# Performance work log

Hardware: AMD Instinct MI355X
Metric: run time of the kernel (lower is better)

Reference implementation:

```python
"""Two layers of a chunk-causal hybrid streaming-encoder trunk.

Each layer is one sandwich-normalised mixer sub-layer:
    h = RMSNorm_pre(x)
    z = h @ W_in   (one combined projection; columns partitioned among all mixers)
    A: banded chunk attention (own chunk + 8 previous chunks of 64 frames) with a
       learned per-head relative-position bias indexed by clipped distance,
       times a SiLU gate path
    B: short gated conv  B * dwconv3_causal(C * h_b), times a SiLU gate path
    C: chunked gMLP spatial gating  u * (W_s LN(v) + b) over 128-frame chunks,
       W_s lower-triangular per channel group, times a SiLU gate path
    each branch -> D_MODEL via its own projection, merged by per-channel sigmoid
    gates computed from h, then one output projection W_out
    x <- x + RMSNorm_post(merged @ W_out)
Input  x: (BATCH, SEQ, D_MODEL) float32; per-layer parameters stacked over DEPTH.
Output: (BATCH, SEQ, D_MODEL).
"""
import jax, jax.numpy as jnp
from jax import lax
import numpy as np

D_MODEL = 2048
BATCH = 8
SEQ = 2048
DEPTH = 2

CHUNK = 64
N_PREV_CHUNKS = 8
BAND = (N_PREV_CHUNKS + 1) * CHUNK

D_ATT = D_MODEL // 2
N_HEADS_A = 16
HEAD_DIM_A = D_ATT // N_HEADS_A
MAX_REL = 256
N_REL = CHUNK + MAX_REL

D_CONV = D_MODEL // 2
CONV_WIDTH = 3

D_SGU = D_MODEL // 2
SGU_CHUNK = 128
N_GROUPS_C = 8
GROUP_CH = D_SGU // N_GROUPS_C

N_BRANCH = 3
EPS = 1e-6
NEG_INF = -1e30

SPLIT_SIZES = (D_ATT, D_ATT, D_ATT, D_ATT,
               D_CONV, D_CONV, D_CONV, D_CONV,
               D_SGU, D_SGU, D_SGU,
               N_BRANCH * D_MODEL)
IN_COLS = sum(SPLIT_SIZES)


def _rms_norm(x, g):
    xf = x.astype(jnp.float32)
    r = lax.rsqrt(jnp.mean(xf * xf, axis=-1, keepdims=True) + EPS)
    return (xf * r * g.astype(jnp.float32)).astype(x.dtype)


def _layer_norm(x, g, b):
    xf = x.astype(jnp.float32)
    mu = jnp.mean(xf, axis=-1, keepdims=True)
    var = jnp.mean(jnp.square(xf - mu), axis=-1, keepdims=True)
    y = (xf - mu) * lax.rsqrt(var + EPS) * g.astype(jnp.float32) + b.astype(jnp.float32)
    return y.astype(x.dtype)


def _band_bias(rel_bias):
    q_idx = jnp.arange(CHUNK)[:, None]
    k_idx = jnp.arange(BAND)[None, :]
    dist = q_idx + N_PREV_CHUNKS * CHUNK - k_idx
    idx = jnp.clip(dist, -(CHUNK - 1), MAX_REL) + (CHUNK - 1)
    return rel_bias[:, idx].astype(jnp.float32)


def _chunk_band_attention(q, k, v, rel_bias):
    b, s, h, dh = q.shape
    n_chunks = s // CHUNK
    pad = N_PREV_CHUNKS * CHUNK
    kp = jnp.pad(k, ((0, 0), (pad, 0), (0, 0), (0, 0)))
    vp = jnp.pad(v, ((0, 0), (pad, 0), (0, 0), (0, 0)))
    qc = q.reshape(b, n_chunks, CHUNK, h, dh).transpose(1, 0, 2, 3, 4)
    bias = _band_bias(rel_bias)
    scale = HEAD_DIM_A ** -0.5
    k_off = jnp.arange(BAND)

    def one_chunk(args):
        c, qb = args
        start = c * CHUNK
        kb = lax.dynamic_slice_in_dim(kp, start, BAND, axis=1)
        vb = lax.dynamic_slice_in_dim(vp, start, BAND, axis=1)
        sc = jnp.einsum('bqhd,bkhd->bhqk', qb, kb).astype(jnp.float32) * scale + bias
        valid = (start - pad + k_off) >= 0
        sc = jnp.where(valid[None, None, None, :], sc, NEG_INF)
        p = jax.nn.softmax(sc, axis=-1).astype(vb.dtype)
        return jnp.einsum('bhqk,bkhd->bqhd', p, vb)

    out = lax.map(one_chunk, (jnp.arange(n_chunks), qc))
    return out.transpose(1, 0, 2, 3, 4).reshape(b, s, h * dh)


def _causal_dwconv(x, w):
    return lax.conv_general_dilated(
        x, w[:, None, :].astype(x.dtype), window_strides=(1,),
        padding=[(CONV_WIDTH - 1, 0)], dimension_numbers=('NWC', 'WIO', 'NWC'),
        feature_group_count=x.shape[-1])


def _spatial_gating(u, v, ln_g, ln_b, sp_w, sp_b):
    b, s, _ = v.shape
    vn = _layer_norm(v, ln_g, ln_b)
    vg = vn.reshape(b, s // SGU_CHUNK, SGU_CHUNK, N_GROUPS_C, GROUP_CH)
    mask = jnp.tril(jnp.ones((SGU_CHUNK, SGU_CHUNK), dtype=sp_w.dtype))
    mixed = jnp.einsum('gts,bnsgc->bntgc', sp_w * mask, vg)
    mixed = mixed + sp_b.T[None, None, :, :, None]
    return u * mixed.reshape(b, s, D_SGU)


def _layer(x, pre_g, w_in, rel_bias, conv_w, ln_g, ln_b, sp_w, sp_b,
           w_a, w_b, w_c, w_out, post_g):
    b, s, _ = x.shape
    h = _rms_norm(x, pre_g)
    z = h @ w_in
    points = [int(p) for p in np.cumsum(SPLIT_SIZES)[:-1]]
    (q, k, v, g_a, gate_bb, gate_cc, h_b, g_b,
     u, v_c, g_c, m) = jnp.split(z, points, axis=-1)

    heads = lambda t: t.reshape(b, s, N_HEADS_A, HEAD_DIM_A)
    o_a = _chunk_band_attention(heads(q), heads(k), heads(v), rel_bias)
    y_a = (o_a * jax.nn.silu(g_a)) @ w_a

    o_b = gate_bb * _causal_dwconv(gate_cc * h_b, conv_w)
    y_b = (o_b * jax.nn.silu(g_b)) @ w_b

    o_c = _spatial_gating(jax.nn.gelu(u), jax.nn.gelu(v_c), ln_g, ln_b, sp_w, sp_b)
    y_c = (o_c * jax.nn.silu(g_c)) @ w_c

    gts = jax.nn.sigmoid(m.astype(jnp.float32)).astype(x.dtype)
    gt_a, gt_b, gt_c = jnp.split(gts, N_BRANCH, axis=-1)
    merged = gt_a * y_a + gt_b * y_b + gt_c * y_c
    y = merged @ w_out
    return x + _rms_norm(y, post_g)


def setup_inputs(seed: int = 0) -> dict:
    key = jax.random.key(seed)
    ks = jax.random.split(key, 16)
    L = DEPTH
    nrm = lambda k, shape, sc: jax.random.normal(k, shape, jnp.float32) * sc
    return {
        "x": nrm(ks[0], (BATCH, SEQ, D_MODEL), 1.0),
        "pre_norm": 1.0 + nrm(ks[1], (L, D_MODEL), 0.02),
        "w_in": nrm(ks[2], (L, D_MODEL, IN_COLS), D_MODEL ** -0.5),
        "rel_bias": nrm(ks[3], (L, N_HEADS_A, N_REL), 0.2),
        "conv_w": nrm(ks[4], (L, CONV_WIDTH, D_CONV), 0.5),
        "sgu_ln_g": 1.0 + nrm(ks[5], (L, D_SGU), 0.02),
        "sgu_ln_b": nrm(ks[6], (L, D_SGU), 0.02),
        "spatial_w": nrm(ks[7], (L, N_GROUPS_C, SGU_CHUNK, SGU_CHUNK), SGU_CHUNK ** -0.5),
        "spatial_b": 1.0 + nrm(ks[8], (L, N_GROUPS_C, SGU_CHUNK), 0.1),
        "w_branch_a": nrm(ks[9], (L, D_ATT, D_MODEL), D_ATT ** -0.5),
        "w_branch_b": nrm(ks[10], (L, D_CONV, D_MODEL), D_CONV ** -0.5),
        "w_branch_c": nrm(ks[11], (L, D_SGU, D_MODEL), D_SGU ** -0.5),
        "w_out": nrm(ks[12], (L, D_MODEL, D_MODEL), D_MODEL ** -0.5),
        "post_norm": 1.0 + nrm(ks[13], (L, D_MODEL), 0.02),
    }


def reference(x, pre_norm, w_in, rel_bias, conv_w, sgu_ln_g, sgu_ln_b,
              spatial_w, spatial_b, w_branch_a, w_branch_b, w_branch_c,
              w_out, post_norm):
    for i in range(DEPTH):
        x = _layer(x, pre_norm[i], w_in[i], rel_bias[i], conv_w[i],
                   sgu_ln_g[i], sgu_ln_b[i], spatial_w[i], spatial_b[i],
                   w_branch_a[i], w_branch_b[i], w_branch_c[i],
                   w_out[i], post_norm[i])
    return x
```

## Files before the change

### kernel.hip

```cpp
#include <hip/hip_runtime.h>
#include <hip/hip_cooperative_groups.h>
#include <cstdio>
#include <cstdint>
namespace cg = cooperative_groups;

#define LAS __attribute__((address_space(3)))
typedef unsigned short bf16_t;
typedef short bf16x8 __attribute__((ext_vector_type(8)));
typedef float f32x4 __attribute__((ext_vector_type(4)));
typedef float f32x2 __attribute__((ext_vector_type(2)));
typedef float f32x16 __attribute__((ext_vector_type(16)));
typedef unsigned u32x4 __attribute__((ext_vector_type(4)));
typedef unsigned u32x2 __attribute__((ext_vector_type(2)));
typedef __bf16 bf16x2_t __attribute__((ext_vector_type(2)));

#ifndef MK_N_LAUNCHES
#define MK_N_LAUNCHES 1
#endif

constexpr int MT = 16384;
constexpr int SEQ = 2048;
constexpr int DM = 2048;
constexpr int NIN = 17408;
constexpr int DH = 1024;
constexpr int NREL = 320;
constexpr int PT = MT + 64;
constexpr float LOG2E = 1.4426950408889634f;
constexpr float QSCALE = 0.125f * LOG2E;
constexpr float EPSN = 1e-6f;

constexpr size_t MiB = 1u << 20;
constexpr size_t WS_WIN = 2 * MiB;
constexpr size_t WS_WBR = 138 * MiB;
constexpr size_t WS_WOUT = 162 * MiB;
constexpr size_t WS_H = 178 * MiB;
constexpr size_t WS_SEG = 242 * MiB;
constexpr size_t WS_GATES = 594 * MiB;
constexpr size_t WS_O = 786 * MiB;
constexpr size_t WS_SGUW = 882 * MiB;
constexpr size_t WS_VT = 884 * MiB;
constexpr size_t WS_VCT = 918 * MiB;
constexpr size_t WS_END = 952 * MiB;
constexpr size_t SEGB = 32 * MiB;
constexpr size_t WS_MERGED32 = WS_SEG;
constexpr size_t WS_MERGED16 = WS_SEG + 4 * SEGB;
constexpr size_t WS_Y = WS_SEG + 6 * SEGB;

constexpr int LDS_BYTES = 163840;

__device__ __forceinline__ unsigned pk2(float lo, float hi) { f32x2 v = {lo, hi}; bf16x2_t b = __builtin_convertvector(v, bf16x2_t); return __builtin_bit_cast(unsigned, b); }
__device__ __forceinline__ float bflo(unsigned u) { return __uint_as_float(u << 16); }
__device__ __forceinline__ float bfhi(unsigned u) { return __uint_as_float(u & 0xffff0000u); }
__device__ __forceinline__ float fast_sigmoid(float w) { return __builtin_amdgcn_rcpf(1.0f + __builtin_amdgcn_exp2f(-w * LOG2E)); }
__device__ __forceinline__ float wave_sum(float v) {
#pragma unroll
    for (int o = 1; o < 64; o <<= 1) v += __shfl_xor(v, o);
    return v;
}
#define MFMA32(a, b, c) __builtin_amdgcn_mfma_f32_32x32x16_bf16((a), (b), (c), 0, 0, 0)

namespace pg8 {
constexpr int BM = 256, BK = 64, HALF = 128, HTB = HALF * BK * 2, STAGE_BYTES = 8 * HTB, NXCD = 8, WGM = 8;
__device__ __forceinline__ int lds_byte(int r, int c) { const int st = (r >> 4) * 2 + (c >> 5), rr = r & 15, cc = c & 31, ob = rr * 64 + cc * 2; return st * 1024 + (ob ^ (((ob >> 9) & 1) << 5)); }
__device__ __forceinline__ void stage_rc(int b, int& R, int& C) { const int st = b / 1024, sb = b % 1024, swz = sb ^ (((sb >> 9) & 1) << 5); R = (st >> 1) * 16 + swz / 64; C = (st & 1) * 32 + (swz % 64) / 2; }
__device__ __forceinline__ int perm32(int rho) { const int n = rho >> 4, i = rho & 15; return 8 * (i >> 2) + 4 * n + (i & 3); }

struct Unit { int pm, pn, z; };
struct Gemm { const bf16_t* A; const bf16_t* Bt; int M, N, K; size_t zA, zB; };

template <int NZ> struct TileOrder {
    int nM, nN, nwg, G, c;
    __device__ void init(int M, int N, int G_, int c_) { nM = M / BM; nN = N / BM; nwg = nM * nN; G = G_; c = c_; }
    __device__ bool next(int i, Unit& u) const {
// ... 29 lines not shown
            for (int bj = 0; bj < 2; ++bj) {
                const f32x4 a0 = acc[ai][bj][m][0], a1 = acc[ai][bj][m][1];
                const f32x2 p0 = act2<MODE>((f32x2){a0[0], a0[1]}, sc), p1 = act2<MODE>((f32x2){a0[2], a0[3]}, sc);
                const f32x2 p2 = act2<MODE>((f32x2){a1[0], a1[1]}, sc), p3 = act2<MODE>((f32x2){a1[2], a1[3]}, sc);
                u32x4 w; w.x = pk2(p0.x, p0.y); w.y = pk2(p1.x, p1.y); w.z = pk2(p2.x, p2.y); w.w = pk2(p3.x, p3.y);
                if constexpr (!TR) {
                    *(u32x4*)(base + (size_t)row * ldc + col0 + bj * HALF) = w;
                } else {
                    bf16_t* tp = base + (size_t)(col0 + bj * HALF) * PT + row;
                    tp[0 * (size_t)PT] = (bf16_t)(w.x & 0xffffu); tp[1 * (size_t)PT] = (bf16_t)(w.x >> 16);
                    tp[2 * (size_t)PT] = (bf16_t)(w.y & 0xffffu); tp[3 * (size_t)PT] = (bf16_t)(w.y >> 16);
                    tp[4 * (size_t)PT] = (bf16_t)(w.z & 0xffffu); tp[5 * (size_t)PT] = (bf16_t)(w.z >> 16);
                    tp[6 * (size_t)PT] = (bf16_t)(w.w & 0xffffu); tp[7 * (size_t)PT] = (bf16_t)(w.w >> 16);
                }
            }
        }
}
struct EpiIn {
    static constexpr bool PERM = true;
    unsigned char* seg;
    bf16_t* gates;
    bf16_t* vt; bf16_t* vct;
    __device__ __forceinline__ bool reset(const Unit&) const { return true; }
    __device__ __forceinline__ void operator()(const f32x4 (&acc)[2][2][4][2], const Unit& u, int wr, int wc, int fr, int fq) const {
        const int colt = u.pn * BM;
        const int row0 = u.pm * BM + wr * 64 + fr;
        const int lc = wc * 32 + 8 * fq;
        if (colt >= 11 * DH) { epi_in_tile<3, false>(acc, gates, 3 * DM, row0, colt - 11 * DH + lc, 1.f); return; }
        const int s = colt >> 10; const int col0 = (colt & 1023) + lc;
        bf16_t* base = (bf16_t*)(seg + (size_t)s * SEGB);
        if (s == 3 || s == 7 || s == 10) epi_in_tile<1, false>(acc, base, DH, row0, col0, 1.f);
        else if (s == 8) epi_in_tile<2, false>(acc, base, DH, row0, col0, 1.f);
        else if (s == 9) epi_in_tile<2, true>(acc, vct, 0, row0, col0, 1.f);
        else if (s == 2) epi_in_tile<0, true>(acc, vt, 0, row0, col0, 1.f);
        else epi_in_tile<0, false>(acc, base, DH, row0, col0, s == 0 ? QSCALE : 1.f);
    }
};

struct EpiPlain {
    static constexpr bool PERM = true;
    bf16_t* O; int ldc;
    __device__ __forceinline__ bool reset(const Unit&) const { return true; }
    __device__ __forceinline__ void operator()(const f32x4 (&acc)[2][2][4][2], const Unit& u, int wr, int wc, int fr, int fq) const {
        const int row0 = u.pm * BM + wr * 64 + fr, col0 = u.pn * BM + wc * 32 + 8 * fq;
#pragma unroll
        for (int ai = 0; ai < 2; ++ai)
#pragma unroll
            for (int m = 0; m < 4; ++m) { bf16_t* rowp = O + (size_t)(row0 + ai * HALF + m * 16) * ldc + col0;
#pragma unroll
                for (int bj = 0; bj < 2; ++bj) { const f32x4 v0 = acc[ai][bj][m][0], v1 = acc[ai][bj][m][1];
                    u32x4 w; w.x = pk2(v0[0], v0[1]); w.y = pk2(v0[2], v0[3]); w.z = pk2(v1[0], v1[1]); w.w = pk2(v1[2], v1[3]);
                    *(u32x4*)(rowp + bj * HALF) = w; } }
    }
};

struct EpiMerge {
    static constexpr bool PERM = true;
    const bf16_t* __restrict__ gates; bf16_t* __restrict__ out;
    __device__ __forceinline__ bool reset(const Unit& u) const { return u.z == 2; }
    __device__ __forceinline__ void operator()(f32x4 (&acc)[2][2][4][2], const Unit& u, int wr, int wc, int fr, int fq) const {
        const int row0 = u.pm * BM + wr * 64 + fr, col0 = u.pn * BM + wc * 32 + 8 * fq;
        const int z = u.z;
        const bf16_t* gz = gates + (size_t)row0 * (3 * DM) + z * DM + col0;
        if (z < 2) {
#pragma unroll
            for (int ai = 0; ai < 2; ++ai) {
                u32x4 gn[4][2], gd[4][2];
#pragma unroll
                for (int m = 0; m < 4; ++m)
#pragma unroll
                    for (int bj = 0; bj < 2; ++bj) { const bf16_t* p = gz + (size_t)(ai * HALF + m * 16) * (3 * DM) + bj * HALF; gn[m][bj] = *(const u32x4*)p; gd[m][bj] = *(const u32x4*)(p + DM); }
#pragma unroll
                for (int m = 0; m < 4; ++m)
#pragma unroll
                    for (int bj = 0; bj < 2; ++bj) {
                        const u32x4 a = gn[m][bj], d = gd[m][bj];
                        f32x4& v0 = acc[ai][bj][m][0]; f32x4& v1 = acc[ai][bj][m][1];
                        v0[0] *= bflo(a.x) * __builtin_amdgcn_rcpf(bflo(d.x)); v0[1] *= bfhi(a.x) * __builtin_amdgcn_rcpf(bfhi(d.x));
                        v0[2] *= bflo(a.y) * __builtin_amdgcn_rcpf(bflo(d.y)); v0[3] *= bfhi(a.y) * __builtin_amdgcn_rcpf(bfhi(d.y));
                        v1[0] *= bflo(a.z) * __builtin_amdgcn_rcpf(bflo(d.z)); v1[1] *= bfhi(a.z) * __builtin_amdgcn_rcpf(bfhi(d.z));
                        v1[2] *= bflo(a.w) * __builtin_amdgcn_rcpf(bflo(d.w)); v1[3] *= bfhi(a.w) * __builtin_amdgcn_rcpf(bfhi(d.w));
                    }
// ... 1 lines not shown
        } else {
#pragma unroll
            for (int ai = 0; ai < 2; ++ai) {
                u32x4 gn[4][2];
#pragma unroll
                for (int m = 0; m < 4; ++m)
#pragma unroll
                    for (int bj = 0; bj < 2; ++bj) gn[m][bj] = *(const u32x4*)(gz + (size_t)(ai * HALF + m * 16) * (3 * DM) + bj * HALF);
#pragma unroll
                for (int m = 0; m < 4; ++m)
#pragma unroll
                    for (int bj = 0; bj < 2; ++bj) {
                        const u32x4 a = gn[m][bj];
                        const f32x4 v0 = acc[ai][bj][m][0], v1 = acc[ai][bj][m][1];
                        u32x4 w; w.x = pk2(v0[0] * bflo(a.x), v0[1] * bfhi(a.x)); w.y = pk2(v0[2] * bflo(a.y), v0[3] * bfhi(a.y));
                        w.z = pk2(v1[0] * bflo(a.z), v1[1] * bfhi(a.z)); w.w = pk2(v1[2] * bflo(a.w), v1[3] * bfhi(a.w));
                        *(u32x4*)(out + (size_t)(row0 + ai * HALF + m * 16) * DM + col0 + bj * HALF) = w;
                    }
            }
        }
    }
};

template <class Epi, class Sched, bool ALIGN_EPI>
__device__ __forceinline__ void gemm_phase(LAS unsigned char* lds, const Gemm g, const Sched& S, const Epi& E) {
    const int tid = threadIdx.x, wid = __builtin_amdgcn_readfirstlane(tid >> 6), lane = tid & 63, wr = wid >> 2, wc = wid & 3, fr = lane & 15, fq = lane >> 4;
    const int K = g.K, nt = K / BK;
    unsigned voffA[2], voffB[2];
#pragma unroll
    for (int i = 0; i < 2; ++i) { int R, C; stage_rc(tid * 16 + i * 8192, R, C); const int Rb = Epi::PERM ? ((R & ~31) + perm32(R & 31)) : R;
        voffA[i] = (unsigned)(R * K + C) * 2u; voffB[i] = (unsigned)(Rb * K + C) * 2u; }
    const size_t kstep = (size_t)(BK * 2);
    const size_t hstep = (size_t)HALF * K * 2;
    const size_t tstep = 2 * hstep;
    const unsigned ldsw = (unsigned)wid * 1024u;
    const int aoff = lds_byte(wr * 64 + fr, fq * 8), boff = lds_byte(wc * 32 + fr, fq * 8);
#define PG8_SA(b, h) (((b) * 2 + (h)) * HTB)
#define PG8_SB(b, h) ((4 + (b) * 2 + (h)) * HTB)
#define PG8_STAGE(bufoff, gbase, voff) do { _Pragma("unroll") for (int _i = 0; _i < 2; ++_i) \
        __builtin_amdgcn_global_load_lds((const unsigned*)((const char*)(gbase) + (voff)[_i]), (LAS unsigned*)(lds + (bufoff) + ldsw + _i * 8192), 16, 0, 0); } while (0)
#define PG8_LDA(dst, b, h) do { _Pragma("unroll") for (int m = 0; m < 4; ++m) _Pragma("unroll") for (int k = 0; k < 2; ++k) dst[m][k] = *(const LAS bf16x8*)(lds + PG8_SA(b, h) + aoff + m * 2048 + k * 1024); } while (0)
#define PG8_LDB(dst, b, h) do { _Pragma("unroll") for (int n = 0; n < 2; ++n) _Pragma("unroll") for (int k = 0; k < 2; ++k) dst[n][k] = *(const LAS bf16x8*)(lds + PG8_SB(b, h) + boff + n * 2048 + k * 1024); } while (0)
#define PG8_MMA(ai, bj, At, Bt) do { __builtin_amdgcn_s_setprio(1); _Pragma("unroll") for (int m = 0; m < 4; ++m) _Pragma("unroll") for (int n = 0; n < 2; ++n) _Pragma("unroll") for (int k = 0; k < 2; ++k) \
        acc[ai][bj][m][n] = __builtin_amdgcn_mfma_f32_16x16x32_bf16(Bt[n][k], At[m][k], acc[ai][bj][m][n], 0, 0, 0); __builtin_amdgcn_s_setprio(0); } while (0)
#define PG8_WAIT_V(n) asm volatile("s_waitcnt vmcnt(" #n ")" ::: "memory")
#define PG8_WAIT_L(n) asm volatile("s_waitcnt lgkmcnt(" #n ")" ::: "memory")
#define PG8_BAR __builtin_amdgcn_s_barrier()
#define PG8_SCHED __builtin_amdgcn_sched_barrier(0)
    Unit cur, nxt; int ui = 0;
    if (!S.next(0, cur)) return;
    f32x4 acc[2][2][4][2];
#pragma unroll
    for (int a = 0; a < 2; ++a)
#pragma unroll
        for (int b = 0; b < 2; ++b)
#pragma unroll
            for (int m = 0; m < 4; ++m)
#pragma unroll
                for (int n = 0; n < 2; ++n) acc[a][b][m][n] = (f32x4){0.f, 0.f, 0.f, 0.f};
    bf16x8 At[4][2], B0[2][2], B1[2][2];
    const char* cA = (const char*)g.A + (size_t)cur.z * g.zA + (size_t)cur.pm * tstep; const char* cB = (const char*)g.Bt + (size_t)cur.z * g.zB + (size_t)cur.pn * tstep;
    PG8_STAGE(PG8_SB(0, 0), cB, voffB); PG8_STAGE(PG8_SB(0, 1), cB + hstep, voffB); PG8_STAGE(PG8_SA(0, 0), cA, voffA); PG8_STAGE(PG8_SA(0, 1), cA + hstep, voffA);
    if (wr == 1) PG8_BAR;
    PG8_WAIT_V(2); PG8_BAR;
    PG8_STAGE(PG8_SB(1, 0), cB + kstep, voffB); PG8_STAGE(PG8_SA(1, 0), cA + kstep, voffA); PG8_STAGE(PG8_SB(1, 1), cB + hstep + kstep, voffB);
    PG8_WAIT_V(6); PG8_BAR;
    for (;;) {
// ... 112 lines not shown
            __builtin_amdgcn_fence(__ATOMIC_ACQUIRE, "agent");
            asm volatile("s_waitcnt vmcnt(0)" ::: "memory");
        }
    }
    __syncthreads();
}

__device__ __forceinline__ void transpose_item(const float* __restrict__ W, int K, int N, bf16_t* __restrict__ WT, LAS float* scr, int item, int lane) {
    const int nblk = N / 32, kb = item / nblk, nb = item - kb * nblk, k0 = 64 * kb, n0 = 32 * nb;
    float tv[32];
#pragma unroll
    for (int i = 0; i < 32; ++i) { const int kk = 2 * i + (lane >> 5); tv[i] = W[(size_t)(k0 + kk) * N + n0 + (lane & 31)]; }
#pragma unroll
    for (int i = 0; i < 32; ++i) { const int kk = 2 * i + (lane >> 5); scr[kk * 33 + (lane & 31)] = tv[i]; }
    asm volatile("s_waitcnt lgkmcnt(0)" ::: "memory");
    const int c = lane & 7;
#pragma unroll
    for (int j = 0; j < 4; ++j) { const int n = (lane >> 3) + 8 * j; const LAS float* s = scr + (8 * c) * 33 + n;
        u32x4 o; o.x = pk2(s[0 * 33], s[1 * 33]); o.y = pk2(s[2 * 33], s[3 * 33]); o.z = pk2(s[4 * 33], s[5 * 33]); o.w = pk2(s[6 * 33], s[7 * 33]);
        *(u32x4*)(WT + (size_t)(n0 + n) * K + k0 + 8 * c) = o; }
    asm volatile("s_waitcnt lgkmcnt(0)" ::: "memory");
}

template <bool HAS_Y, bool WRITE_H>
__device__ __forceinline__ void row_pass(const float* __restrict__ xin, const bf16_t* __restrict__ Y, const float* __restrict__ post_g, float* xout,
                                         const float* __restrict__ pre_g, bf16_t* __restrict__ H, int gw, int NGW, int lane) {
    for (int row = gw; row < MT; row += NGW) {
        float xv[4][8];
#pragma unroll
        for (int j = 0; j < 4; ++j) { const int col = (j * 64 + lane) * 8; const f32x4 a = *(const f32x4*)(xin + (size_t)row * DM + col), b = *(const f32x4*)(xin + (size_t)row * DM + col + 4);
#pragma unroll
            for (int e = 0; e < 4; ++e) { xv[j][e] = a[e]; xv[j][4 + e] = b[e]; } }
        if constexpr (HAS_Y) {
            float yv[4][8]; float ss = 0.f;
#pragma unroll
            for (int j = 0; j < 4; ++j) { const int col = (j * 64 + lane) * 8; const u32x4 w = *(const u32x4*)(Y + (size_t)row * DM + col);
                yv[j][0] = bflo(w.x); yv[j][1] = bfhi(w.x); yv[j][2] = bflo(w.y); yv[j][3] = bfhi(w.y); yv[j][4] = bflo(w.z); yv[j][5] = bfhi(w.z); yv[j][6] = bflo(w.w); yv[j][7] = bfhi(w.w);
#pragma unroll
                for (int e = 0; e < 8; ++e) ss += yv[j][e] * yv[j][e]; }
            const float r = 1.0f / sqrtf(wave_sum(ss) * (1.0f / DM) + EPSN);
#pragma unroll
            for (int j = 0; j < 4; ++j) { const int col = (j * 64 + lane) * 8; const f32x4 ga = *(const f32x4*)(post_g + col), gb = *(const f32x4*)(post_g + col + 4);
#pragma unroll
                for (int e = 0; e < 4; ++e) { xv[j][e] += yv[j][e] * r * ga[e]; xv[j][4 + e] += yv[j][4 + e] * r * gb[e]; }
                *(f32x4*)(xout + (size_t)row * DM + col) = (f32x4){xv[j][0], xv[j][1], xv[j][2], xv[j][3]};
                *(f32x4*)(xout + (size_t)row * DM + col + 4) = (f32x4){xv[j][4], xv[j][5], xv[j][6], xv[j][7]}; }
        }
        if constexpr (WRITE_H) {
            float ss = 0.f;
#pragma unroll
            for (int j = 0; j < 4; ++j)
#pragma unroll
                for (int e = 0; e < 8; ++e) ss += xv[j][e] * xv[j][e];
            const float r = 1.0f / sqrtf(wave_sum(ss) * (1.0f / DM) + EPSN);
#pragma unroll
            for (int j = 0; j < 4; ++j) { const int col = (j * 64 + lane) * 8; const f32x4 ga = *(const f32x4*)(pre_g + col), gb = *(const f32x4*)(pre_g + col + 4);
                u32x4 w; w.x = pk2(xv[j][0] * r * ga[0], xv[j][1] * r * ga[1]); w.y = pk2(xv[j][2] * r * ga[2], xv[j][3] * r * ga[3]);
                w.z = pk2(xv[j][4] * r * gb[0], xv[j][5] * r * gb[1]); w.w = pk2(xv[j][6] * r * gb[2], xv[j][7] * r * gb[3]);
                *(u32x4*)(H + (size_t)row * DM + col) = w; }
        }
    }
}

constexpr int ATP = 144;
constexpr int ATT_WAVE_LDS = 2 * 64 * ATP;
__device__ __forceinline__ void attn_item(const bf16_t* __restrict__ Q, const bf16_t* __restrict__ Kb, const bf16_t* __restrict__ VT, const bf16_t* __restrict__ GA,
                                          bf16_t* __restrict__ OA, const LAS float* btab, LAS unsigned char* wl, int b, int c, int h, int half, int lane) {
    const int r = lane & 31, hh = lane >> 5;
    const int rl = lane >> 3, cl = lane & 7;
    const int tokq = b * SEQ + c * 64 + half * 32;
    const int qloc = half * 32 + r;
    const int pr = (r & ~12) | ((r & 4) << 1) | ((r & 8) >> 1);
    const int jmin = c >= 8 ? 0 : 8 - c;
    const int tk0 = b * SEQ + (c - 8 + jmin) * 64;
    const bf16_t* kg = Kb + (size_t)(tk0 + rl) * DH + h * 64 + cl * 8;
    const bf16_t* vg = VT + (size_t)(h * 64 + rl) * PT + tk0 + cl * 8;
    LAS unsigned char* Kt = wl; LAS unsigned char* Vt = wl + 64 * ATP;
    const int stoff = rl * ATP + cl * 16;
    u32x4 kr[8], vr[8];
#pragma unroll
    for (int i = 0; i < 8; ++i) { kr[i] = *(const u32x4*)(kg + (size_t)(8 * i) * DH); vr[i] = *(const u32x4*)(vg + (size_t)(8 * i) * PT); }
    bf16x8 qf[4];
// ... 208 lines not shown
}

#ifndef X_ATT
#define X_ATT 0
#endif
#ifndef X_CONV
#define X_CONV 0
#endif
#ifndef X_SGU
#define X_SGU 0
#endif
struct Args { const float* in[14]; float* out; unsigned char* ws; int ph_lo, ph_hi; };
constexpr int NPH = 11;

__device__ __forceinline__ void phase_prologue(const Args& args, LAS unsigned char* lds) {
    const int tid = threadIdx.x, lane = tid & 63, wave = __builtin_amdgcn_readfirstlane(tid >> 6);
    const int G = gridDim.x, blk = blockIdx.x, gw = blk * 8 + wave, NGW = G * 8;
    unsigned char* ws = args.ws;
    LAS float* scr = (LAS float*)(lds + wave * 16384);
    constexpr int I_IN = (DM / 64) * (NIN / 32), I_BR = (DH / 64) * (DM / 32), I_OUT = (DM / 64) * (DM / 32);
    constexpr int PER_L = I_IN + 3 * I_BR + I_OUT;
    for (int it = gw; it < 2 * PER_L; it += NGW) {
        const int l = it / PER_L; int r = it - l * PER_L;
        if (r < I_IN) { transpose_item(args.in[2] + (size_t)l * DM * NIN, DM, NIN, (bf16_t*)(ws + WS_WIN + (size_t)l * 68 * MiB), scr, r, lane); continue; } r -= I_IN;
        if (r < 3 * I_BR) { const int br = r / I_BR; r -= br * I_BR; const float* src = (br == 0 ? args.in[9] : (br == 1 ? args.in[10] : args.in[11])) + (size_t)l * DH * DM;
            transpose_item(src, DH, DM, (bf16_t*)(ws + WS_WBR + (size_t)(l * 3 + br) * 4 * MiB), scr, r, lane); continue; } r -= 3 * I_BR;
        transpose_item(args.in[12] + (size_t)l * DM * DM, DM, DM, (bf16_t*)(ws + WS_WOUT + (size_t)l * 8 * MiB), scr, r, lane);
    }
    { bf16_t* wb = (bf16_t*)(ws + WS_SGUW); const float* sp_w = args.in[7];
      for (int e = blk * 512 + tid; e < 2 * 8 * 128 * 128; e += G * 512) { const int t = (e >> 7) & 127, s = e & 127; const unsigned p = pk2(sp_w[e], 0.f); wb[e] = (s <= t) ? (bf16_t)(p & 0xffffu) : (bf16_t)0; } }
    row_pass<false, true>(args.in[0], nullptr, nullptr, nullptr, args.in[1], (bf16_t*)(ws + WS_H), gw, NGW, lane);
}

template <int L> __device__ __forceinline__ void phase_in(const Args& args, LAS unsigned char* lds) {
    unsigned char* ws = args.ws;
    pg8::Gemm g{(const bf16_t*)(ws + WS_H), (const bf16_t*)(ws + WS_WIN + (size_t)L * 68 * MiB), MT, NIN, DM, 0, 0};
    pg8::TileOrder<1> S; S.init(MT, NIN, gridDim.x, blockIdx.x);
    pg8::EpiIn E{ws + WS_SEG, (bf16_t*)(ws + WS_GATES), (bf16_t*)(ws + WS_VT), (bf16_t*)(ws + WS_VCT)};
    pg8::gemm_phase<pg8::EpiIn, pg8::TileOrder<1>, true>(lds, g, S, E);
}

template <int L> __device__ __forceinline__ void phase_mix(const Args& args, LAS unsigned char* lds) {
    const int tid = threadIdx.x, lane = tid & 63, wave = __builtin_amdgcn_readfirstlane(tid >> 6);
    const int G = gridDim.x, blk = blockIdx.x;
    unsigned char* ws = args.ws;
    const bf16_t* segb = (const bf16_t*)(ws + WS_SEG);
    bf16_t* OA = (bf16_t*)(ws + WS_O);
    constexpr size_t SE = (size_t)MT * DH;
    LAS float* btab = (LAS float*)(lds + 8 * ATT_WAVE_LDS + wave * 1280);
    LAS unsigned char* wl = lds + wave * ATT_WAVE_LDS;
    int cur_h = -1;
    constexpr int XA = (L == 0 ? X_ATT : 0) * 1024, XC = (L == 0 ? X_CONV : 0) * 512, XS = (L == 0 ? X_SGU : 0) * 256;
    for (int uu = blk; uu < 1792 + XA + XC + XS; uu += G) {
        int u = uu;
        if (uu >= 1792) { const int x = uu - 1792; u = x < XA ? (x & 1023) : (x < XA + XC ? 1024 + ((x - XA) & 511) : 1536 + ((x - XA - XC) & 255)); }
        if (u < 1024) {
            const int hg = u & 3, b = (u >> 2) & 7, c = u >> 5;
            const int h = hg * 4 + (wave >> 1), half = wave & 1;
            if (h != cur_h) { const float* rb = args.in[3] + (size_t)(L * 16 + h) * NREL;
#pragma unroll
                for (int i = 0; i < 5; ++i) btab[i * 64 + lane] = rb[i * 64 + lane] * LOG2E;
                cur_h = h; }
// ... 8 lines not shown
    }
}

template <int L> __device__ __forceinline__ void phase_br(const Args& args, LAS unsigned char* lds) {
    unsigned char* ws = args.ws;
    pg8::Gemm g{(const bf16_t*)(ws + WS_O), (const bf16_t*)(ws + WS_WBR + (size_t)L * 12 * MiB), MT, DM, DH, (size_t)32 * MiB, (size_t)4 * MiB};
    pg8::TileOrder<3> S; S.init(MT, DM, gridDim.x, blockIdx.x);
    pg8::EpiMerge E{(const bf16_t*)(ws + WS_GATES), (bf16_t*)(ws + WS_MERGED16)};
    pg8::gemm_phase<pg8::EpiMerge, pg8::TileOrder<3>, true>(lds, g, S, E);
}

template <int L> __device__ __forceinline__ void phase_out(const Args& args, LAS unsigned char* lds) {
    unsigned char* ws = args.ws;
    pg8::Gemm g{(const bf16_t*)(ws + WS_MERGED16), (const bf16_t*)(ws + WS_WOUT + (size_t)L * 8 * MiB), MT, DM, DM, 0, 0};
    pg8::TileOrder<1> S; S.init(MT, DM, gridDim.x, blockIdx.x);
    pg8::EpiPlain E{(bf16_t*)(ws + WS_Y), DM};
    pg8::gemm_phase<pg8::EpiPlain, pg8::TileOrder<1>, true>(lds, g, S, E);
}

template <int L> __device__ __forceinline__ void phase_row(const Args& args) {
    const int tid = threadIdx.x, lane = tid & 63, wave = __builtin_amdgcn_readfirstlane(tid >> 6);
    const int gw = blockIdx.x * 8 + wave, NGW = gridDim.x * 8;
    unsigned char* ws = args.ws;
    if (L == 0) row_pass<true, true>(args.in[0], (const bf16_t*)(ws + WS_Y), args.in[13], args.out, args.in[1] + DM, (bf16_t*)(ws + WS_H), gw, NGW, lane);
    else row_pass<true, false>(args.out, (const bf16_t*)(ws + WS_Y), args.in[13] + DM, args.out, nullptr, nullptr, gw, NGW, lane);
}

__global__ void __launch_bounds__(512, 2) mk_fwd(const Args args) {
    extern __shared__ __attribute__((aligned(16))) unsigned char lds_raw[];
    LAS unsigned char* lds = (LAS unsigned char*)lds_raw;
    const int lo = args.ph_lo, hi = args.ph_hi;
    volatile LAS unsigned* bst = (volatile LAS unsigned*)(lds + LDS_BYTES - 64);
    if (threadIdx.x < 2) bst[threadIdx.x] = 0u;
    __syncthreads();
    XcdBarrier xbar; xbar.bar = (unsigned*)args.ws; xbar.x = 0; xbar.st = nullptr;
    if (hi - lo > 1) xbar = xcd_barrier_post((unsigned*)args.ws, bst);
#define IN(k) (lo <= (k) && (k) < hi)
#define SEAM(k) do { if (IN((k) + 1)) { if ((k) == 0) cg::this_grid().sync(); else xcd_barrier(xbar); } } while (0)
#ifndef REP_PRO
#define REP_PRO 1
#endif
#ifndef REP_IN
#define REP_IN 1
#endif
#ifndef REP_MIX
#define REP_MIX 1
#endif
#ifndef REP_BR
#define REP_BR 1
#endif
#ifndef REP_OUT
#define REP_OUT 1
#endif
#ifndef REP_ROW
#define REP_ROW 1
#endif
#ifndef REP_SYNC
#define REP_SYNC 0
#endif
    if (IN(0)) { for (int rep = 0; rep < REP_PRO; ++rep) phase_prologue(args, lds); SEAM(0); for (int rep = 0; rep < REP_SYNC; ++rep) cg::this_grid().sync(); }
    if (IN(1)) { for (int rep = 0; rep < REP_IN; ++rep) phase_in<0>(args, lds); SEAM(1); }
    if (IN(2)) { for (int rep = 0; rep < REP_MIX; ++rep) phase_mix<0>(args, lds); SEAM(2); }
    if (IN(3)) { for (int rep = 0; rep < REP_BR; ++rep) phase_br<0>(args, lds); SEAM(3); }
    if (IN(4)) { for (int rep = 0; rep < REP_OUT; ++rep) phase_out<0>(args, lds); SEAM(4); }
    if (IN(5)) { for (int rep = 0; rep < REP_ROW; ++rep) phase_row<0>(args); SEAM(5); }
    if (IN(6)) { phase_in<1>(args, lds); SEAM(6); }
    if (IN(7)) { phase_mix<1>(args, lds); SEAM(7); }
    if (IN(8)) { phase_br<1>(args, lds); SEAM(8); }
    if (IN(9)) { phase_out<1>(args, lds); SEAM(9); }
    if (IN(10)) { phase_row<1>(args); }
#undef IN
#undef SEAM
}

extern "C" void kernel_launch(void* const* d_in, const int* in_sizes, int n_in, void* d_out, int out_size, void* d_ws, size_t ws_size, hipStream_t stream) {
    static int grid = 0;
    if (grid == 0) {
        if (n_in != 14 || out_size != MT * DM || ws_size < WS_END) { fprintf(stderr, "kernel_launch: unexpected shapes (n_in %d out %d ws %zu)\n", n_in, out_size, ws_size); grid = -1; return; }
        int dev = 0, cus = 0, per_cu = 0;
        hipGetDevice(&dev);
        hipDeviceGetAttribute(&cus, hipDeviceAttributeMultiprocessorCount, dev);
        if (hipFuncSetAttribute((const void*)mk_fwd, hipFuncAttributeMaxDynamicSharedMemorySize, LDS_BYTES) != hipSuccess) { fprintf(stderr, "kernel_launch: hipFuncSetAttribute failed\n"); grid = -1; return; }
        if (hipOccupancyMaxActiveBlocksPerMultiprocessor(&per_cu, (const void*)mk_fwd, 512, LDS_BYTES) != hipSuccess || per_cu < 1) { fprintf(stderr, "kernel_launch: occupancy query says %d\n", per_cu); per_cu = 1; }
        (void)hipGetLastError();
        grid = cus * 1;
    }
    if (grid < 0) return;
    (void)hipMemsetAsync(d_ws, 0, 16384, stream);
    Args a{};
    for (int i = 0; i < 14; ++i) a.in[i] = (const float*)d_in[i];
    a.out = (float*)d_out; a.ws = (unsigned char*)d_ws;
#if MK_N_LAUNCHES == 1
    a.ph_lo = 0; a.ph_hi = NPH;
    void* kargs[] = {&a};
    hipError_t e = hipLaunchCooperativeKernel((const void*)mk_fwd, dim3(grid), dim3(512), kargs, LDS_BYTES, stream);
    if (e != hipSuccess) fprintf(stderr, "cooperative launch failed: %s (grid %d)\n", hipGetErrorString(e), grid);
#else
    for (int p = 0; p < NPH; ++p) { a.ph_lo = p; a.ph_hi = p + 1; hipLaunchKernelGGL(mk_fwd, dim3(grid), dim3(512), LDS_BYTES, stream, a); }
#endif
}
```

Before: 3.290 ms.

## Compute gate-projection columns with int8 MFMA using per-row and per-column scales

Splits the input projection so the gate columns (3*DM) use an int8 GEMM. Activations are quantized per row in the row pass and weights per column in a new quantization phase. The sigmoid gate epilogue dequantizes with these scales. The aim is to halve operand bytes and use the higher int8 MFMA rate on that slice, at the cost of extra passes, a new barrier and int8 quantization error in the gates. It also adds a gate-load prefetch hook to the merge epilogue and replaces the first grid sync with the XCD barrier.

```diff
diff --git a/kernel.hip b/kernel.hip
--- a/kernel.hip
+++ b/kernel.hip
@@ -13,6 +13,7 @@
 typedef unsigned u32x4 __attribute__((ext_vector_type(4)));
 typedef unsigned u32x2 __attribute__((ext_vector_type(2)));
 typedef __bf16 bf16x2_t __attribute__((ext_vector_type(2)));
+typedef int i32x4 __attribute__((ext_vector_type(4)));
 
 #ifndef MK_N_LAUNCHES
 #define MK_N_LAUNCHES 1
@@ -28,6 +29,7 @@
 constexpr float LOG2E = 1.4426950408889634f;
 constexpr float QSCALE = 0.125f * LOG2E;
 constexpr float EPSN = 1e-6f;
+constexpr int NBF = 11 * 1024;
 
 constexpr size_t MiB = 1u << 20;
 constexpr size_t WS_WIN = 2 * MiB;
@@ -40,7 +42,11 @@
 constexpr size_t WS_SGUW = 882 * MiB;
 constexpr size_t WS_VT = 884 * MiB;
 constexpr size_t WS_VCT = 918 * MiB;
-constexpr size_t WS_END = 952 * MiB;
+constexpr size_t WS_H8 = 952 * MiB;
+constexpr size_t WS_W8 = 984 * MiB;
+constexpr size_t WS_HS = 1008 * MiB;
+constexpr size_t WS_END = 1009 * MiB;
+constexpr size_t WS_COLMAX = 16384;
 constexpr size_t SEGB = 32 * MiB;
 constexpr size_t WS_MERGED32 = WS_SEG;
 constexpr size_t WS_MERGED16 = WS_SEG + 4 * SEGB;
@@ -49,6 +55,9 @@
 constexpr int LDS_BYTES = 163840;
 
 __device__ __forceinline__ unsigned pk2(float lo, float hi) { f32x2 v = {lo, hi}; bf16x2_t b = __builtin_convertvector(v, bf16x2_t); return __builtin_bit_cast(unsigned, b); }
+__device__ __forceinline__ unsigned q8x4(float a, float b, float c, float d) {
+    const int ia = (int)__builtin_rintf(a), ib = (int)__builtin_rintf(b), ic = (int)__builtin_rintf(c), id = (int)__builtin_rintf(d);
+    return (unsigned)(ia & 0xff) | ((unsigned)(ib & 0xff) << 8) | ((unsigned)(ic & 0xff) << 16) | ((unsigned)id << 24); }
 __device__ __forceinline__ float bflo(unsigned u) { return __uint_as_float(u << 16); }
 __device__ __forceinline__ float bfhi(unsigned u) { return __uint_as_float(u & 0xffff0000u); }
 __device__ __forceinline__ float fast_sigmoid(float w) { return __builtin_amdgcn_rcpf(1.0f + __builtin_amdgcn_exp2f(-w * LOG2E)); }
@@ -124,11 +133,11 @@
     bf16_t* gates;
     bf16_t* vt; bf16_t* vct;
     __device__ __forceinline__ bool reset(const Unit&) const { return true; }
+    __device__ __forceinline__ void prefetch(const Unit&, int, int, int, int, float&) const {}
     __device__ __forceinline__ void operator()(const f32x4 (&acc)[2][2][4][2], const Unit& u, int wr, int wc, int fr, int fq) const {
         const int colt = u.pn * BM;
         const int row0 = u.pm * BM + wr * 64 + fr;
         const int lc = wc * 32 + 8 * fq;
-        if (colt >= 11 * DH) { epi_in_tile<3, false>(acc, gates, 3 * DM, row0, colt - 11 * DH + lc, 1.f); return; }
         const int s = colt >> 10; const int col0 = (colt & 1023) + lc;
         bf16_t* base = (bf16_t*)(seg + (size_t)s * SEGB);
         if (s == 3 || s == 7 || s == 10) epi_in_tile<1, false>(acc, base, DH, row0, col0, 1.f);
@@ -139,10 +148,45 @@
     }
 };
 
+struct EpiGate8 {
+    static constexpr bool PERM = true;
+    bf16_t* __restrict__ gates; const float* __restrict__ hs; const float* __restrict__ colmax;
+    __device__ __forceinline__ bool reset(const Unit&) const { return true; }
+    __device__ __forceinline__ void operator()(const f32x4 (&acc)[2][2][4][2], const Unit& u, int wr, int wc, int fr, int fq) const {
+        const int row0 = u.pm * BM + wr * 64 + fr, col0 = u.pn * BM + wc * 32 + 8 * fq;
+        float cs[2][8];
+#pragma unroll
+        for (int bj = 0; bj < 2; ++bj) { const f32x4 a = *(const f32x4*)(colmax + col0 + bj * HALF), b = *(const f32x4*)(colmax + col0 + bj * HALF + 4);
+#pragma unroll
+            for (int e = 0; e < 4; ++e) { cs[bj][e] = a[e] * (-LOG2E / 127.f); cs[bj][4 + e] = b[e] * (-LOG2E / 127.f); } }
+#pragma unroll
+        for (int ai = 0; ai < 2; ++ai)
+#pragma unroll
+            for (int m = 0; m < 4; ++m) {
+                const int row = row0 + ai * HALF + m * 16;
+                const float rs = hs[row];
+#pragma unroll
+                for (int bj = 0; bj < 2; ++bj) {
+                    const i32x4 a0 = __builtin_bit_cast(i32x4, acc[ai][bj][m][0]), a1 = __builtin_bit_cast(i32x4, acc[ai][bj][m][1]);
+                    float r[8];
+#pragma unroll
+                    for (int e = 0; e < 8; ++e) {
+                        const float v = (float)(e < 4 ? a0[e & 3] : a1[e & 3]) * rs;
+                        const float t = fminf(v * cs[bj][e], 20.f);
+                        r[e] = __builtin_amdgcn_rcpf(1.0f + __builtin_amdgcn_exp2f(t));
+                    }
+                    u32x4 w; w.x = pk2(r[0], r[1]); w.y = pk2(r[2], r[3]); w.z = pk2(r[4], r[5]); w.w = pk2(r[6], r[7]);
+                    *(u32x4*)(gates + (size_t)row * (3 * DM) + col0 + bj * HALF) = w;
+                }
+            }
+    }
+};
+
 struct EpiPlain {
     static constexpr bool PERM = true;
     bf16_t* O; int ldc;
     __device__ __forceinline__ bool reset(const Unit&) const { return true; }
+    __device__ __forceinline__ void prefetch(const Unit&, int, int, int, int, float&) const {}
     __device__ __forceinline__ void operator()(const f32x4 (&acc)[2][2][4][2], const Unit& u, int wr, int wc, int fr, int fq) const {
         const int row0 = u.pm * BM + wr * 64 + fr, col0 = u.pn * BM + wc * 32 + 8 * fq;
 #pragma unroll
@@ -160,6 +204,21 @@
     static constexpr bool PERM = true;
     const bf16_t* __restrict__ gates; bf16_t* __restrict__ out;
     __device__ __forceinline__ bool reset(const Unit& u) const { return u.z == 2; }
+    __device__ __forceinline__ void prefetch(const Unit& u, int wr, int wc, int fr, int fq, float& dummy) const {
+        const int row0 = u.pm * BM + wr * 64 + fr, col0 = u.pn * BM + wc * 32 + 8 * fq;
+        const bf16_t* p = gates + (size_t)row0 * (3 * DM) + u.z * DM + col0;
+        asm volatile("" : "+v"(p));
+        const bool two = u.z < 2;
+#pragma unroll
+        for (int i = 0; i < 8; ++i) {
+            asm volatile("global_load_dword %0, %1, off" : "+v"(dummy) : "v"(p) : "memory");
+            asm volatile("global_load_dword %0, %1, off offset:256" : "+v"(dummy) : "v"(p) : "memory");
+            if (two) { const bf16_t* p2 = p + DM;
+                asm volatile("global_load_dword %0, %1, off" : "+v"(dummy) : "v"(p2) : "memory");
+                asm volatile("global_load_dword %0, %1, off offset:256" : "+v"(dummy) : "v"(p2) : "memory"); }
+            p += (size_t)(i == 3 ? 16 + 64 : 16) * (3 * DM);
+        }
+    }
     __device__ __forceinline__ void operator()(f32x4 (&acc)[2][2][4][2], const Unit& u, int wr, int wc, int fr, int fq) const {
         const int row0 = u.pm * BM + wr * 64 + fr, col0 = u.pn * BM + wc * 32 + 8 * fq;
         const int z = u.z;
@@ -207,7 +266,7 @@
     }
 };
 
-template <class Epi, class Sched, bool ALIGN_EPI>
+template <class Epi, class Sched, bool ALIGN_EPI, bool I8 = false>
 __device__ __forceinline__ void gemm_phase(LAS unsigned char* lds, const Gemm g, const Sched& S, const Epi& E) {
     const int tid = threadIdx.x, wid = __builtin_amdgcn_readfirstlane(tid >> 6), lane = tid & 63, wr = wid >> 2, wc = wid & 3, fr = lane & 15, fq = lane >> 4;
     const int K = g.K, nt = K / BK;
@@ -226,8 +285,9 @@
         __builtin_amdgcn_global_load_lds((const unsigned*)((const char*)(gbase) + (voff)[_i]), (LAS unsigned*)(lds + (bufoff) + ldsw + _i * 8192), 16, 0, 0); } while (0)
 #define PG8_LDA(dst, b, h) do { _Pragma("unroll") for (int m = 0; m < 4; ++m) _Pragma("unroll") for (int k = 0; k < 2; ++k) dst[m][k] = *(const LAS bf16x8*)(lds + PG8_SA(b, h) + aoff + m * 2048 + k * 1024); } while (0)
 #define PG8_LDB(dst, b, h) do { _Pragma("unroll") for (int n = 0; n < 2; ++n) _Pragma("unroll") for (int k = 0; k < 2; ++k) dst[n][k] = *(const LAS bf16x8*)(lds + PG8_SB(b, h) + boff + n * 2048 + k * 1024); } while (0)
-#define PG8_MMA(ai, bj, At, Bt) do { __builtin_amdgcn_s_setprio(1); _Pragma("unroll") for (int m = 0; m < 4; ++m) _Pragma("unroll") for (int n = 0; n < 2; ++n) _Pragma("unroll") for (int k = 0; k < 2; ++k) \
-        acc[ai][bj][m][n] = __builtin_amdgcn_mfma_f32_16x16x32_bf16(Bt[n][k], At[m][k], acc[ai][bj][m][n], 0, 0, 0); __builtin_amdgcn_s_setprio(0); } while (0)
+#define PG8_MMA(ai, bj, At, Bt) do { __builtin_amdgcn_s_setprio(1); _Pragma("unroll") for (int m = 0; m < 4; ++m) _Pragma("unroll") for (int n = 0; n < 2; ++n) _Pragma("unroll") for (int k = 0; k < 2; ++k) { \
+        if constexpr (I8) acc[ai][bj][m][n] = __builtin_bit_cast(f32x4, __builtin_amdgcn_mfma_i32_16x16x64_i8(__builtin_bit_cast(i32x4, Bt[n][k]), __builtin_bit_cast(i32x4, At[m][k]), __builtin_bit_cast(i32x4, acc[ai][bj][m][n]), 0, 0, 0)); \
+        else acc[ai][bj][m][n] = __builtin_amdgcn_mfma_f32_16x16x32_bf16(Bt[n][k], At[m][k], acc[ai][bj][m][n], 0, 0, 0); } __builtin_amdgcn_s_setprio(0); } while (0)
 #define PG8_WAIT_V(n) asm volatile("s_waitcnt vmcnt(" #n ")" ::: "memory")
 #define PG8_WAIT_L(n) asm volatile("s_waitcnt lgkmcnt(" #n ")" ::: "memory")
 #define PG8_BAR __builtin_amdgcn_s_barrier()
@@ -386,9 +446,40 @@
     asm volatile("s_waitcnt lgkmcnt(0)" ::: "memory");
 }
 
+template <bool QUANT>
+__device__ __forceinline__ void gate_weight_item(const float* __restrict__ W, int K, int N, unsigned char* __restrict__ W8, unsigned* colmax, int nbase, LAS float* scr, int item, int lane) {
+    constexpr int NBG = 3 * DM / 32;
+    const int kb = item / NBG, nb = item - kb * NBG, k0 = 64 * kb, n0 = nbase + 32 * nb;
+    float tv[32];
+#pragma unroll
+    for (int i = 0; i < 32; ++i) { const int kk = 2 * i + (lane >> 5); tv[i] = W[(size_t)(k0 + kk) * N + n0 + (lane & 31)]; }
+    if constexpr (!QUANT) {
+        float mx = 0.f;
+#pragma unroll
+        for (int i = 0; i < 32; ++i) mx = fmaxf(mx, fabsf(tv[i]));
+        mx = fmaxf(mx, __shfl_xor(mx, 32));
+        if (lane < 32) atomicMax(colmax + (n0 - nbase) + lane, __float_as_uint(mx));
+    } else {
+        const float qs = 127.f / fmaxf(__uint_as_float(colmax[(n0 - nbase) + (lane & 31)]), 1e-30f);
+#pragma unroll
+        for (int i = 0; i < 32; ++i) { const int kk = 2 * i + (lane >> 5); scr[kk * 33 + (lane & 31)] = tv[i] * qs; }
+        asm volatile("s_waitcnt lgkmcnt(0)" ::: "memory");
+        const int n = lane >> 1, kh = (lane & 1) * 32;
+        const LAS float* s = scr + kh * 33 + n;
+        u32x4 o0, o1;
+        o0.x = q8x4(s[0 * 33], s[1 * 33], s[2 * 33], s[3 * 33]);     o0.y = q8x4(s[4 * 33], s[5 * 33], s[6 * 33], s[7 * 33]);
+        o0.z = q8x4(s[8 * 33], s[9 * 33], s[10 * 33], s[11 * 33]);   o0.w = q8x4(s[12 * 33], s[13 * 33], s[14 * 33], s[15 * 33]);
+        o1.x = q8x4(s[16 * 33], s[17 * 33], s[18 * 33], s[19 * 33]); o1.y = q8x4(s[20 * 33], s[21 * 33], s[22 * 33], s[23 * 33]);
+        o1.z = q8x4(s[24 * 33], s[25 * 33], s[26 * 33], s[27 * 33]); o1.w = q8x4(s[28 * 33], s[29 * 33], s[30 * 33], s[31 * 33]);
+        unsigned char* dst = W8 + (size_t)(n0 - nbase + n) * K + k0 + kh;
+        *(u32x4*)dst = o0; *(u32x4*)(dst + 16) = o1;
+        asm volatile("s_waitcnt lgkmcnt(0)" ::: "memory");
+    }
+}
+
 template <bool HAS_Y, bool WRITE_H>
 __device__ __forceinline__ void row_pass(const float* __restrict__ xin, const bf16_t* __restrict__ Y, const float* __restrict__ post_g, float* xout,
-                                         const float* __restrict__ pre_g, bf16_t* __restrict__ H, int gw, int NGW, int lane) {
+                                         const float* __restrict__ pre_g, bf16_t* __restrict__ H, unsigned char* __restrict__ H8, float* __restrict__ HS, int gw, int NGW, int lane) {
     for (int row = gw; row < MT; row += NGW) {
         float xv[4][8];
 #pragma unroll
@@ -417,11 +508,22 @@
 #pragma unroll
                 for (int e = 0; e < 8; ++e) ss += xv[j][e] * xv[j][e];
             const float r = 1.0f / sqrtf(wave_sum(ss) * (1.0f / DM) + EPSN);
+            float amax = 0.f;
 #pragma unroll
             for (int j = 0; j < 4; ++j) { const int col = (j * 64 + lane) * 8; const f32x4 ga = *(const f32x4*)(pre_g + col), gb = *(const f32x4*)(pre_g + col + 4);
-                u32x4 w; w.x = pk2(xv[j][0] * r * ga[0], xv[j][1] * r * ga[1]); w.y = pk2(xv[j][2] * r * ga[2], xv[j][3] * r * ga[3]);
-                w.z = pk2(xv[j][4] * r * gb[0], xv[j][5] * r * gb[1]); w.w = pk2(xv[j][6] * r * gb[2], xv[j][7] * r * gb[3]);
+#pragma unroll
+                for (int e = 0; e < 4; ++e) { xv[j][e] *= r * ga[e]; xv[j][4 + e] *= r * gb[e]; amax = fmaxf(amax, fmaxf(fabsf(xv[j][e]), fabsf(xv[j][4 + e]))); }
+                u32x4 w; w.x = pk2(xv[j][0], xv[j][1]); w.y = pk2(xv[j][2], xv[j][3]); w.z = pk2(xv[j][4], xv[j][5]); w.w = pk2(xv[j][6], xv[j][7]);
                 *(u32x4*)(H + (size_t)row * DM + col) = w; }
+#pragma unroll
+            for (int o = 1; o < 64; o <<= 1) amax = fmaxf(amax, __shfl_xor(amax, o));
+            amax = fmaxf(amax, 1e-20f);
+            const float qs = 127.f / amax;
+            if (lane == 0) HS[row] = amax * (1.f / 127.f);
+#pragma unroll
+            for (int j = 0; j < 4; ++j) { const int col = (j * 64 + lane) * 8;
+                u32x2 w8; w8.x = q8x4(xv[j][0] * qs, xv[j][1] * qs, xv[j][2] * qs, xv[j][3] * qs); w8.y = q8x4(xv[j][4] * qs, xv[j][5] * qs, xv[j][6] * qs, xv[j][7] * qs);
+                *(u32x2*)(H8 + (size_t)row * DM + col) = w8; }
         }
     }
 }
@@ -676,22 +778,45 @@
     constexpr int PER_L = I_IN + 3 * I_BR + I_OUT;
     for (int it = gw; it < 2 * PER_L; it += NGW) {
         const int l = it / PER_L; int r = it - l * PER_L;
-        if (r < I_IN) { transpose_item(args.in[2] + (size_t)l * DM * NIN, DM, NIN, (bf16_t*)(ws + WS_WIN + (size_t)l * 68 * MiB), scr, r, lane); continue; } r -= I_IN;
+        if (r < I_IN) { const int kb = r / (NIN / 32), nb = r - kb * (NIN / 32);
+            if (nb * 32 < NBF) transpose_item(args.in[2] + (size_t)l * DM * NIN, DM, NIN, (bf16_t*)(ws + WS_WIN + (size_t)l * 68 * MiB), scr, r, lane);
+            else gate_weight_item<false>(args.in[2] + (size_t)l * DM * NIN, DM, NIN, nullptr, (unsigned*)(ws + WS_COLMAX) + l * 3 * DM, NBF, scr, kb * (3 * DM / 32) + (nb - NBF / 32), lane);
+            continue; } r -= I_IN;
         if (r < 3 * I_BR) { const int br = r / I_BR; r -= br * I_BR; const float* src = (br == 0 ? args.in[9] : (br == 1 ? args.in[10] : args.in[11])) + (size_t)l * DH * DM;
             transpose_item(src, DH, DM, (bf16_t*)(ws + WS_WBR + (size_t)(l * 3 + br) * 4 * MiB), scr, r, lane); continue; } r -= 3 * I_BR;
         transpose_item(args.in[12] + (size_t)l * DM * DM, DM, DM, (bf16_t*)(ws + WS_WOUT + (size_t)l * 8 * MiB), scr, r, lane);
     }
     { bf16_t* wb = (bf16_t*)(ws + WS_SGUW); const float* sp_w = args.in[7];
       for (int e = blk * 512 + tid; e < 2 * 8 * 128 * 128; e += G * 512) { const int t = (e >> 7) & 127, s = e & 127; const unsigned p = pk2(sp_w[e], 0.f); wb[e] = (s <= t) ? (bf16_t)(p & 0xffffu) : (bf16_t)0; } }
-    row_pass<false, true>(args.in[0], nullptr, nullptr, nullptr, args.in[1], (bf16_t*)(ws + WS_H), gw, NGW, lane);
+    row_pass<false, true>(args.in[0], nullptr, nullptr, nullptr, args.in[1], (bf16_t*)(ws + WS_H), ws + WS_H8, (float*)(ws + WS_HS), gw, NGW, lane);
+}
+
+__device__ __forceinline__ void phase_quant(const Args& args, LAS unsigned char* lds) {
+    const int tid = threadIdx.x, lane = tid & 63, wave = __builtin_amdgcn_readfirstlane(tid >> 6);
+    const int gw = blockIdx.x * 8 + wave, NGW = gridDim.x * 8;
+    unsigned char* ws = args.ws;
+    LAS float* scr = (LAS float*)(lds + wave * 16384);
+    constexpr int PER_L = (DM / 64) * (3 * DM / 32);
+    for (int it = gw; it < 2 * PER_L; it += NGW) {
+        const int l = it / PER_L, r = it - l * PER_L;
+        gate_weight_item<true>(args.in[2] + (size_t)l * DM * NIN, DM, NIN, ws + WS_W8 + (size_t)l * 12 * MiB, (unsigned*)(ws + WS_COLMAX) + l * 3 * DM, NBF, scr, r, lane);
+    }
 }
 
 template <int L> __device__ __forceinline__ void phase_in(const Args& args, LAS unsigned char* lds) {
     unsigned char* ws = args.ws;
-    pg8::Gemm g{(const bf16_t*)(ws + WS_H), (const bf16_t*)(ws + WS_WIN + (size_t)L * 68 * MiB), MT, NIN, DM, 0, 0};
-    pg8::TileOrder<1> S; S.init(MT, NIN, gridDim.x, blockIdx.x);
-    pg8::EpiIn E{ws + WS_SEG, (bf16_t*)(ws + WS_GATES), (bf16_t*)(ws + WS_VT), (bf16_t*)(ws + WS_VCT)};
-    pg8::gemm_phase<pg8::EpiIn, pg8::TileOrder<1>, true>(lds, g, S, E);
+    {
+        pg8::Gemm g{(const bf16_t*)(ws + WS_H), (const bf16_t*)(ws + WS_WIN + (size_t)L * 68 * MiB), MT, NBF, DM, 0, 0};
+        pg8::TileOrder<1> S; S.init(MT, NBF, gridDim.x, blockIdx.x);
+        pg8::EpiIn E{ws + WS_SEG, (bf16_t*)(ws + WS_GATES), (bf16_t*)(ws + WS_VT), (bf16_t*)(ws + WS_VCT)};
+        pg8::gemm_phase<pg8::EpiIn, pg8::TileOrder<1>, true>(lds, g, S, E);
+    }
+    {
+        pg8::Gemm g{(const bf16_t*)(ws + WS_H8), (const bf16_t*)(ws + WS_W8 + (size_t)L * 12 * MiB), MT, 3 * DM, DM / 2, 0, 0};
+        pg8::TileOrder<1> S; S.init(MT, 3 * DM, gridDim.x, blockIdx.x);
+        pg8::EpiGate8 E{(bf16_t*)(ws + WS_GATES), (const float*)(ws + WS_HS), (const float*)(ws + WS_COLMAX) + L * 3 * DM};
+        pg8::gemm_phase<pg8::EpiGate8, pg8::TileOrder<1>, true, true>(lds, g, S, E);
+    }
 }
 
 template <int L> __device__ __forceinline__ void phase_mix(const Args& args, LAS unsigned char* lds) {
@@ -746,8 +871,8 @@
     const int tid = threadIdx.x, lane = tid & 63, wave = __builtin_amdgcn_readfirstlane(tid >> 6);
     const int gw = blockIdx.x * 8 + wave, NGW = gridDim.x * 8;
     unsigned char* ws = args.ws;
-    if (L == 0) row_pass<true, true>(args.in[0], (const bf16_t*)(ws + WS_Y), args.in[13], args.out, args.in[1] + DM, (bf16_t*)(ws + WS_H), gw, NGW, lane);
-    else row_pass<true, false>(args.out, (const bf16_t*)(ws + WS_Y), args.in[13] + DM, args.out, nullptr, nullptr, gw, NGW, lane);
+    if (L == 0) row_pass<true, true>(args.in[0], (const bf16_t*)(ws + WS_Y), args.in[13], args.out, args.in[1] + DM, (bf16_t*)(ws + WS_H), ws + WS_H8, (float*)(ws + WS_HS), gw, NGW, lane);
+    else row_pass<true, false>(args.out, (const bf16_t*)(ws + WS_Y), args.in[13] + DM, args.out, nullptr, nullptr, nullptr, nullptr, gw, NGW, lane);
 }
 
 __global__ void __launch_bounds__(512, 2) mk_fwd(const Args args) {
@@ -760,7 +885,8 @@
     XcdBarrier xbar; xbar.bar = (unsigned*)args.ws; xbar.x = 0; xbar.st = nullptr;
     if (hi - lo > 1) xbar = xcd_barrier_post((unsigned*)args.ws, bst);
 #define IN(k) (lo <= (k) && (k) < hi)
-#define SEAM(k) do { if (IN((k) + 1)) { if ((k) == 0) cg::this_grid().sync(); else xcd_barrier(xbar); } } while (0)
+#define SEAM(k) do { if (IN((k) + 1)) xcd_barrier(xbar); } while (0)
+    if (hi > NPH) cg::this_grid().sync();
 #ifndef REP_PRO
 #define REP_PRO 1
 #endif
@@ -782,7 +908,7 @@
 #ifndef REP_SYNC
 #define REP_SYNC 0
 #endif
-    if (IN(0)) { for (int rep = 0; rep < REP_PRO; ++rep) phase_prologue(args, lds); SEAM(0); for (int rep = 0; rep < REP_SYNC; ++rep) cg::this_grid().sync(); }
+    if (IN(0)) { phase_prologue(args, lds); xcd_barrier(xbar); phase_quant(args, lds); SEAM(0); }
     if (IN(1)) { for (int rep = 0; rep < REP_IN; ++rep) phase_in<0>(args, lds); SEAM(1); }
     if (IN(2)) { for (int rep = 0; rep < REP_MIX; ++rep) phase_mix<0>(args, lds); SEAM(2); }
     if (IN(3)) { for (int rep = 0; rep < REP_BR; ++rep) phase_br<0>(args, lds); SEAM(3); }
@@ -810,7 +936,7 @@
         grid = cus * 1;
     }
     if (grid < 0) return;
-    (void)hipMemsetAsync(d_ws, 0, 16384, stream);
+    (void)hipMemsetAsync(d_ws, 0, 65536, stream);
     Args a{};
     for (int i = 0; i < 14; ++i) a.in[i] = (const float*)d_in[i];
     a.out = (float*)d_out; a.ws = (unsigned char*)d_ws;
```

New measurement: 3.041 ms. 1.08x faster.
